# Performance work log

Hardware: AMD Instinct MI355X
Metric: run time of the kernel (lower is better)

## Reference

```python
"""Hybrid conditioned decoder trunk: DEPTH residual layers over all SEQ positions.

Even layers: one combined input projection whose columns are split between
  mixer A (chunked causal gMLP spatial gating, 8 groups x 128 channels) and
  mixer B (Conformer conv module: GLU -> causal depthwise conv(31) -> LayerNorm -> swish,
  1024 channels = 8 channel groups x 128); outputs concatenated -> one output projection.
Odd layers: multi-head latent attention (low-rank q and kv, decoupled shared rotary key,
  per-head QK RMS-norm), block-causal softmax over 128-query blocks.
Every layer: adaLN (shift/scale/gate from conditioning c) around pre-RMSNorm for the mixer
and for the squared-ReLU channel MLP.

Inputs: x (BATCH, SEQ, D_MODEL), c (BATCH, D_MODEL), stacked per-layer weights.
Output: (BATCH, SEQ, D_MODEL).
"""
import jax, jax.numpy as jnp
from jax import lax

D_MODEL = 2048
BATCH = 4
SEQ = 4096
DEPTH = 4

N_EVEN = (DEPTH + 1) // 2
N_ODD = DEPTH // 2
EPS = 1e-6
D_FF = 4 * D_MODEL
GROUP_DIM = 128
D_A = D_MODEL // 2
D_B = D_MODEL - D_A
N_A_GROUPS = D_A // GROUP_DIM
CHUNK = 128
CONV_WIDTH = 31
D_AB_IN = 2 * D_A + 2 * D_B
N_HEADS = 16
Q_RANK = 512
KV_RANK = 512
NOPE_DIM = 128
ROPE_DIM = 64
V_DIM = 128
QK_DIM = NOPE_DIM + ROPE_DIM
D_MLA_IN = Q_RANK + KV_RANK + ROPE_DIM
ROPE_THETA = 10000.0
Q_BLOCK = 128
ATTN_SCALE = QK_DIM ** -0.5


def _rms(x, g):
    xf = x.astype(jnp.float32)
    y = xf * lax.rsqrt(jnp.mean(xf * xf, axis=-1, keepdims=True) + EPS)
    return (y * g.astype(jnp.float32)).astype(x.dtype)


def _layernorm(x, g, b):
    xf = x.astype(jnp.float32)
    mu = jnp.mean(xf, axis=-1, keepdims=True)
    var = jnp.mean(jnp.square(xf - mu), axis=-1, keepdims=True)
    y = (xf - mu) * lax.rsqrt(var + EPS)
    return (y * g.astype(jnp.float32) + b.astype(jnp.float32)).astype(x.dtype)


def _modulate(h, shift, scale):
    return h * (1 + scale[:, None, :]) + shift[:, None, :]


def _spatial_gating(u, v, v_norm_g, w_s, b_s):
    bsz, s, _ = u.shape
    shp = (bsz, s // CHUNK, CHUNK, N_A_GROUPS, GROUP_DIM)
    v = _rms(v.reshape(shp), v_norm_g)
    mask = jnp.tril(jnp.ones((CHUNK, CHUNK), dtype=w_s.dtype))
    mixed = jnp.einsum('gts,bnsgd->bntgd', w_s * mask, v) + b_s.T[None, None, :, :, None]
    return (u.reshape(shp) * mixed).reshape(bsz, s, D_A)


def _conformer_conv(a, g, conv_w, conv_b, ln_g, ln_b):
    y = a * jax.nn.sigmoid(g)
    y = lax.conv_general_dilated(y, conv_w[:, None, :], window_strides=(1,),
                                 padding=[(CONV_WIDTH - 1, 0)],
                                 dimension_numbers=('NWC', 'WIO', 'NWC'),
                                 feature_group_count=D_B) + conv_b
    return jax.nn.silu(_layernorm(y, ln_g, ln_b))


def _even_mixer(h, w_in, sgu_norm_g, sgu_w, sgu_b, conv_w, conv_b, ln_g, ln_b, w_out):
    proj = h @ w_in
    u, v, a, g = jnp.split(proj, [D_A, 2 * D_A, 2 * D_A + D_B], axis=-1)
    out_a = _spatial_gating(jax.nn.gelu(u), jax.nn.gelu(v), sgu_norm_g, sgu_w, sgu_b)
    out_b = _conformer_conv(a, g, conv_w, conv_b, ln_g, ln_b)
    return jnp.concatenate([out_a, out_b], axis=-1) @ w_out


def _rope_tables(s):
    pos = jnp.arange(s, dtype=jnp.float32)
    inv = ROPE_THETA ** (-jnp.arange(0, ROPE_DIM, 2, dtype=jnp.float32) / ROPE_DIM)
    ang = pos[:, None] * inv[None, :]
    return jnp.cos(ang), jnp.sin(ang)


def _apply_rope(x, cos, sin):
    xf = x.astype(jnp.float32)
    x1, x2 = jnp.split(xf, 2, axis=-1)
    return jnp.concatenate([x1 * cos - x2 * sin, x1 * sin + x2 * cos], axis=-1).astype(x.dtype)


def _segment_head_norm(t, g):
    return jnp.concatenate([_rms(t[..., :NOPE_DIM], g[:NOPE_DIM]),
                            _rms(t[..., NOPE_DIM:], g[NOPE_DIM:])], axis=-1)


def _block_causal_attention(q_nope, q_rope, k_nope, k_rope, v):
    s = q_nope.shape[1]
    outs = []
    for i in range(s // Q_BLOCK):
        q0, q1 = i * Q_BLOCK, (i + 1) * Q_BLOCK
        sc = (jnp.einsum('bqhd,bkhd->bhqk', q_nope[:, q0:q1], k_nope[:, :q1])
              + jnp.einsum('bqhr,bkr->bhqk', q_rope[:, q0:q1], k_rope[:, :q1]))
        sc = sc.astype(jnp.float32) * ATTN_SCALE
        qi = q0 + jnp.arange(Q_BLOCK)
        ki = jnp.arange(q1)
        sc = jnp.where(ki[None, :] <= qi[:, None], sc, -jnp.inf)
        p = jax.nn.softmax(sc, axis=-1).astype(v.dtype)
        outs.append(jnp.einsum('bhqk,bkhd->bqhd', p, v[:, :q1]))
    return jnp.concatenate(outs, axis=1)


def _mla_mixer(h, w_in, q_norm_g, kv_norm_g, w_uq, w_ukv, q_head_g, k_head_g, w_out):
    bsz, s, _ = h.shape
    proj = h @ w_in
    c_q, c_kv, k_rope = jnp.split(proj, [Q_RANK, Q_RANK + KV_RANK], axis=-1)
    q = (_rms(c_q, q_norm_g) @ w_uq).reshape(bsz, s, N_HEADS, QK_DIM)
    kv = (_rms(c_kv, kv_norm_g) @ w_ukv).reshape(bsz, s, N_HEADS, NOPE_DIM + V_DIM)
    k_nope, v = jnp.split(kv, [NOPE_DIM], axis=-1)
    q = _segment_head_norm(q, q_head_g)
    k_nope = _rms(k_nope, k_head_g[:NOPE_DIM])
    k_rope = _rms(k_rope, k_head_g[NOPE_DIM:])
    cos, sin = _rope_tables(s)
    q_rope = _apply_rope(q[..., NOPE_DIM:], cos[:, None, :], sin[:, None, :])
    k_rope = _apply_rope(k_rope, cos, sin)
    o = _block_causal_attention(q[..., :NOPE_DIM], q_rope, k_nope, k_rope, v)
    return o.reshape(bsz, s, N_HEADS * V_DIM) @ w_out


def setup_inputs(seed: int = 0) -> dict:
    key = jax.random.key(seed)
    ks = jax.random.split(key, 32)
    f = jnp.float32
    nrm = lambda k, shp, sc: jax.random.normal(k, shp, f) * sc
    d = D_MODEL
    return {
        "x": nrm(ks[0], (BATCH, SEQ, d), 1.0),
        "c": nrm(ks[1], (BATCH, d), 1.0),
        "norm1_g": 1.0 + nrm(ks[2], (DEPTH, d), 0.02),
        "norm2_g": 1.0 + nrm(ks[3], (DEPTH, d), 0.02),
        "ada_w": nrm(ks[4], (DEPTH, d, 6 * d), 0.5 * d ** -0.5),
        "ada_b": nrm(ks[5], (DEPTH, 6 * d), 0.01),
        "mlp_w1": nrm(ks[6], (DEPTH, d, D_FF), d ** -0.5),
        "mlp_w2": nrm(ks[7], (DEPTH, D_FF, d), D_FF ** -0.5),
        "ab_w_in": nrm(ks[8], (N_EVEN, d, D_AB_IN), d ** -0.5),
        "sgu_norm_g": 1.0 + nrm(ks[9], (N_EVEN, N_A_GROUPS, GROUP_DIM), 0.02),
        "sgu_w": nrm(ks[10], (N_EVEN, N_A_GROUPS, CHUNK, CHUNK), CHUNK ** -0.5),
        "sgu_b": 1.0 + nrm(ks[11], (N_EVEN, N_A_GROUPS, CHUNK), 0.02),
        "conv_w": nrm(ks[12], (N_EVEN, CONV_WIDTH, D_B), CONV_WIDTH ** -0.5),
        "conv_b": nrm(ks[13], (N_EVEN, D_B), 0.01),
        "conv_ln_g": 1.0 + nrm(ks[14], (N_EVEN, D_B), 0.02),
        "conv_ln_b": nrm(ks[15], (N_EVEN, D_B), 0.01),
        "ab_w_out": nrm(ks[16], (N_EVEN, D_A + D_B, d), (D_A + D_B) ** -0.5),
        "mla_w_in": nrm(ks[17], (N_ODD, d, D_MLA_IN), d ** -0.5),
        "mla_q_norm_g": 1.0 + nrm(ks[18], (N_ODD, Q_RANK), 0.02),
        "mla_kv_norm_g": 1.0 + nrm(ks[19], (N_ODD, KV_RANK), 0.02),
        "mla_w_uq": nrm(ks[20], (N_ODD, Q_RANK, N_HEADS * QK_DIM), Q_RANK ** -0.5),
        "mla_w_ukv": nrm(ks[21], (N_ODD, KV_RANK, N_HEADS * (NOPE_DIM + V_DIM)), KV_RANK ** -0.5),
        "mla_q_head_g": 1.0 + nrm(ks[22], (N_ODD, QK_DIM), 0.02),
        "mla_k_head_g": 1.0 + nrm(ks[23], (N_ODD, QK_DIM), 0.02),
        "mla_w_out": nrm(ks[24], (N_ODD, N_HEADS * V_DIM, d), (N_HEADS * V_DIM) ** -0.5),
    }


def reference(x, c, norm1_g, norm2_g, ada_w, ada_b, mlp_w1, mlp_w2,
              ab_w_in, sgu_norm_g, sgu_w, sgu_b, conv_w, conv_b, conv_ln_g, conv_ln_b, ab_w_out,
              mla_w_in, mla_q_norm_g, mla_kv_norm_g, mla_w_uq, mla_w_ukv,
              mla_q_head_g, mla_k_head_g, mla_w_out):
    c_act = jax.nn.silu(c.astype(x.dtype))
    for l in range(DEPTH):
        mod = c_act @ ada_w[l] + ada_b[l]
        shift1, scale1, gate1, shift2, scale2, gate2 = jnp.split(mod, 6, axis=-1)
        h = _modulate(_rms(x, norm1_g[l]), shift1, scale1)
        if l % 2 == 0:
            e = l // 2
            mix = _even_mixer(h, ab_w_in[e], sgu_norm_g[e], sgu_w[e], sgu_b[e], conv_w[e],
                              conv_b[e], conv_ln_g[e], conv_ln_b[e], ab_w_out[e])
        else:
            o = l // 2
            mix = _mla_mixer(h, mla_w_in[o], mla_q_norm_g[o], mla_kv_norm_g[o], mla_w_uq[o],
                             mla_w_ukv[o], mla_q_head_g[o], mla_k_head_g[o], mla_w_out[o])
        x = x + gate1[:, None, :] * mix
        h = _modulate(_rms(x, norm2_g[l]), shift2, scale2)
        x = x + gate2[:, None, :] * (jnp.square(jax.nn.relu(h @ mlp_w1[l])) @ mlp_w2[l])
    return x
```

## Files before the change

kernel.hip:

```cpp
#include <hip/hip_runtime.h>
#include <cstdio>
#include <cstdint>
#include <cstring>

#define GEMM_REPS 1
#ifndef MEGA
#define MEGA 1
#endif

constexpr int D = 2048, NB = 4, SEQ = 4096, M = NB * SEQ, DEPTH = 4, DFF = 8192;
constexpr int DA = 1024, NG = 8, GD = 128, CONVW = 31, DABIN = 4096;
constexpr int NH = 16, QR = 512, KVR = 512, NOPE = 128, ROPE = 64, VD = 128, QKD = 192, DMLAIN = 1088, DMLAINP = 1280;
constexpr float EPS = 1e-6f;
constexpr float QSCALE = 0.07216878364870322f * 1.4426950408889634f;

constexpr size_t MiB = 1u << 20;
constexpr size_t WS_CTL = 0, CTL_ZERO_BYTES = 2 * MiB;
constexpr size_t WS_MOD = 2 * MiB, WS_ROPE = 3 * MiB, WS_MODP = 4 * MiB;
constexpr size_t WS_WT = 32 * MiB;
constexpr size_t WT_ABIN = 0, WT_ABOUT = WT_ABIN + (size_t)2 * DABIN * D, WT_MLAIN = WT_ABOUT + (size_t)2 * D * D,
                 WT_UQ = WT_MLAIN + (size_t)2 * DMLAINP * D, WT_UKV = WT_UQ + (size_t)2 * NH * QKD * QR,
                 WT_MLAOUT = WT_UKV + (size_t)2 * 4096 * KVR, WT_W1 = WT_MLAOUT + (size_t)2 * D * D,
                 WT_W2 = WT_W1 + (size_t)DEPTH * DFF * D, WT_END = WT_W2 + (size_t)DEPTH * DFF * D;
static_assert(WS_WT + WT_END * 2 <= 384 * MiB, "weights fit");
// ... 677 lines not shown
    LAS float* vl = (LAS float*)lds; LAS float* wl = (LAS float*)(lds + 65536);
    const bf16* U = ws_bf(p, WS_U); const bf16* VN = ws_bf(p, WS_VN); bf16* AB = ws_bf(p, WS_AB);
    for (int unit = blockIdx.x; unit < NB * (SEQ / 128) * NG; unit += gridDim.x) {
        const int g = unit % NG, row0 = (unit / NG) * 128;
        const float* w = p.sgu_w + ((size_t)e * NG + g) * 128 * 128; const float* bs = p.sgu_b + ((size_t)e * NG + g) * 128;
        for (int i = tid; i < 128 * 128; i += 512) { const int s = i >> 7, d = i & 127; vl[i] = bf2f(VN[(size_t)(row0 + s) * DA + g * GD + d]);
            const int t = i >> 7, ss = i & 127; wl[i] = (ss <= t) ? w[i] : 0.f; }
        __syncthreads();
        const int d = tid & 127, tq = tid >> 7;
        for (int i = 0; i < 32; ++i) { const int t = tq + 4 * i; float acc = 0.f;
            for (int s = 0; s <= t; ++s) acc += wl[t * 128 + s] * vl[s * 128 + d];
            const float mixed = acc + bs[t];
            const size_t ro = (size_t)(row0 + t);
            AB[ro * D + g * GD + d] = (bf16)f2bf(bf2f(U[ro * DA + g * GD + d]) * mixed); }
        __syncthreads();
    }
}

__device__ __forceinline__ void ph_conv_naive(CP p, int e) {
    const int gt = blockIdx.x * 512 + tidx(), NT = gridDim.x * 512;
    const bf16* Y = ws_bf(p, WS_Y); float* Z = ws_f32(p, WS_Z);
    const float* cw = p.conv_w + (size_t)e * CONVW * DA; const float* cb = p.conv_b + (size_t)e * DA;
    for (int idx = gt; idx < M * (DA / 2); idx += NT) {
        const int row = idx / (DA / 2), ch = (idx % (DA / 2)) * 2, t = row % SEQ;
        float a0 = cb[ch], a1 = cb[ch + 1];
        for (int j = 0; j < CONVW; ++j) { const int tt = t - (CONVW - 1) + j;
            if (tt >= 0) { const unsigned y = *(const unsigned*)(Y + (size_t)(row - (CONVW - 1) + j) * DA + ch);
                a0 += cw[j * DA + ch] * bf_lo(y); a1 += cw[j * DA + ch + 1] * bf_hi(y); } }
        *(f32x2*)(Z + (size_t)row * DA + ch) = (f32x2){a0, a1};
    }
}
__device__ __forceinline__ void ph_convln(CP p, int e) {
    const int lane = tidx() & 63, gw = blockIdx.x * 8 + (tidx() >> 6), NGW = gridDim.x * 8;
    const bf16* Z = ws_bf(p, WS_Z); bf16* AB = ws_bf(p, WS_AB);
    const float* lg = p.conv_ln_g + (size_t)e * DA; const float* lb = p.conv_ln_b + (size_t)e * DA;
    f32x4 Gv[4], Bv[4];
#pragma unroll
    for (int j = 0; j < 2; ++j)
#pragma unroll
        for (int q = 0; q < 2; ++q) { const int col = 8 * lane + 512 * j + 4 * q; Gv[2 * j + q] = *(const f32x4*)(lg + col); Bv[2 * j + q] = *(const f32x4*)(lb + col); }
    const int per = (M + NGW - 1) / NGW, r_lo = gw * per, r_hi = (r_lo + per < M) ? r_lo + per : M;
    for (int row = r_lo; row < r_hi; ++row) {
        const u32x4* zr = (const u32x4*)(Z + (size_t)row * DA) + lane; f32x4 v[4]; float s = 0.f;
#pragma unroll
        for (int j = 0; j < 2; ++j) { const u32x4 w = zr[64 * j]; v[2 * j] = (f32x4){bf_lo(w.x), bf_hi(w.x), bf_lo(w.y), bf_hi(w.y)}; v[2 * j + 1] = (f32x4){bf_lo(w.z), bf_hi(w.z), bf_lo(w.w), bf_hi(w.w)}; }
#pragma unroll
        for (int j = 0; j < 4; ++j) s += (v[j].x + v[j].y) + (v[j].z + v[j].w);
        const float mean = wave_sum(s) * (1.0f / DA); float q = 0.f;
#pragma unroll
        for (int j = 0; j < 4; ++j) { v[j] = v[j] - mean; q += (v[j].x * v[j].x + v[j].y * v[j].y) + (v[j].z * v[j].z + v[j].w * v[j].w); }
        const float rstd = 1.0f / sqrtf(wave_sum(q) * (1.0f / DA) + EPS);
        u32x4* o = (u32x4*)(AB + (size_t)row * D + DA) + lane;
#pragma unroll
        for (int j = 0; j < 2; ++j) { u32x4 w;
#pragma unroll
            for (int qq = 0; qq < 2; ++qq) { f32x4 y = v[2 * j + qq] * rstd * Gv[2 * j + qq] + Bv[2 * j + qq]; y.x *= sigmoidf_(y.x); y.y *= sigmoidf_(y.y); y.z *= sigmoidf_(y.z); y.w *= sigmoidf_(y.w);
                if (qq == 0) { w.x = pk2(y.x, y.y); w.y = pk2(y.z, y.w); } else { w.z = pk2(y.x, y.y); w.w = pk2(y.z, y.w); } }
            o[64 * j] = w; }
    }
}

__device__ __forceinline__ void ph_mla_mid(CP p, int o) {
    const int lane = tidx() & 63, gw = blockIdx.x * 8 + (tidx() >> 6), NGW = gridDim.x * 8;
    bf16* CQ = ws_bf(p, WS_CQ); bf16* CKV = ws_bf(p, WS_CKV);
    const float* gq = p.mla_q_norm_g + (size_t)o * QR + lane * 8; const float* gkv = p.mla_kv_norm_g + (size_t)o * KVR + lane * 8;
    const f32x4 gq0 = *(const f32x4*)gq, gq1 = *(const f32x4*)(gq + 4), gk0 = *(const f32x4*)gkv, gk1 = *(const f32x4*)(gkv + 4);
    const int per = (M + NGW - 1) / NGW, r_lo = gw * per, r_hi = (r_lo + per < M) ? r_lo + per : M;
    for (int row = r_lo; row < r_hi; ++row) {
#pragma unroll
        for (int part = 0; part < 2; ++part) {
            bf16* ptr = (part ? CKV : CQ) + (size_t)row * QR + lane * 8;
            const u32x4 v = *(const u32x4*)ptr;
            float f[8] = {bf_lo(v.x), bf_hi(v.x), bf_lo(v.y), bf_hi(v.y), bf_lo(v.z), bf_hi(v.z), bf_lo(v.w), bf_hi(v.w)};
            float ss = 0.f;
#pragma unroll
            for (int j = 0; j < 8; ++j) ss += f[j] * f[j];
            const float rr = 1.0f / sqrtf(wave_sum(ss) * (1.0f / QR) + EPS);
            const f32x4 g0 = part ? gk0 : gq0, g1 = part ? gk1 : gq1;
            u32x4 o4; o4.x = pk2(f[0] * rr * g0.x, f[1] * rr * g0.y); o4.y = pk2(f[2] * rr * g0.z, f[3] * rr * g0.w); o4.z = pk2(f[4] * rr * g1.x, f[5] * rr * g1.y); o4.w = pk2(f[6] * rr * g1.z, f[7] * rr * g1.w);
            *(u32x4*)ptr = o4;
        }
    }
}
__device__ __forceinline__ void kr_post(CP p, int o, int r0) {
    const int lane = tidx() & 63, wv = tidx() >> 6;
    bf16* KR = ws_bf(p, WS_KR); const float* rope = ws_f32(p, WS_ROPE);
    const float krg = (p.mla_k_head_g + (size_t)o * QKD)[NOPE + lane];
    constexpr int NR = 8;
    for (int g = 0; g < 4; ++g) { const int row = r0 + 32 * wv + NR * g;
        float kv[NR], cs[NR], sn[NR];
#pragma unroll
        for (int i = 0; i < NR; ++i) { const int pos = (row + i) % SEQ; kv[i] = bf2f(KR[(size_t)(row + i) * ROPE + lane]); cs[i] = rope[pos * 64 + (lane & 31)]; sn[i] = rope[pos * 64 + 32 + (lane & 31)]; }
#pragma unroll
        for (int i = 0; i < NR; ++i) {
            const float rrk = 1.0f / sqrtf(wave_sum(kv[i] * kv[i]) * (1.0f / ROPE) + EPS);
            const float vn = kv[i] * rrk * krg, partner = __shfl_xor(vn, 32);
            const float outv = (lane < 32) ? (vn * cs[i] - partner * sn[i]) : (partner * sn[i] + vn * cs[i]);
            KR[(size_t)(row + i) * ROPE + lane] = (bf16)f2bf(outv); }
    }
}
__device__ __forceinline__ void ph_k_norm(CP p, int o) {
    const int lane = tidx() & 63, gw = blockIdx.x * 8 + (tidx() >> 6), NGW = gridDim.x * 8;
    bf16* KR = ws_bf(p, WS_KR); const float* rope = ws_f32(p, WS_ROPE);
    const float krg = (p.mla_k_head_g + (size_t)o * QKD)[NOPE + lane];
    const int per = (M + NGW - 1) / NGW, r_lo = gw * per, r_hi = (r_lo + per < M) ? r_lo + per : M;
    constexpr int NR = 8;
    for (int row = r_lo; row < r_hi; row += NR) {
        float kv[NR], cs[NR], sn[NR];
#pragma unroll
        for (int i = 0; i < NR; ++i) { const int rr = (row + i < r_hi) ? row + i : r_hi - 1, pos = rr % SEQ;
            kv[i] = bf2f(KR[(size_t)rr * ROPE + lane]); cs[i] = rope[pos * 64 + (lane & 31)]; sn[i] = rope[pos * 64 + 32 + (lane & 31)]; }
#pragma unroll
        for (int i = 0; i < NR; ++i) if (row + i < r_hi) {
            const float rrk = 1.0f / sqrtf(wave_sum(kv[i] * kv[i]) * (1.0f / ROPE) + EPS);
            const float vn = kv[i] * rrk * krg, partner = __shfl_xor(vn, 32);
            const float outv = (lane < 32) ? (vn * cs[i] - partner * sn[i]) : (partner * sn[i] + vn * cs[i]);
            KR[(size_t)(row + i) * ROPE + lane] = (bf16)f2bf(outv); }
    }
}
__device__ __forceinline__ void ph_attn_naive(CP p, LAS unsigned char* lds) {
    const int lane = tidx() & 63, wave = tidx() >> 6, gw = blockIdx.x * 8 + wave, NGW = gridDim.x * 8;
    const bf16* Q = ws_bf(p, WS_Q); const bf16* KN = ws_bf(p, WS_KN); const bf16* KR = ws_bf(p, WS_KR); const bf16* V = ws_bf(p, WS_V); bf16* O = ws_bf(p, WS_O);
    LAS float* ql = (LAS float*)lds + wave * 192;
    for (int idx = gw; idx < NB * NH * SEQ; idx += NGW) {
        const int bh = idx / SEQ, qq = idx % SEQ, q = (bh & 1) ? (SEQ - 1 - qq) : qq, b = bh / NH, h = bh % NH;
        const size_t rowq = (size_t)b * SEQ + q;
        const bf16* qp = Q + (rowq * NH + h) * QKD;
        ql[lane] = bf2f(qp[lane]); ql[64 + lane] = bf2f(qp[64 + lane]); ql[128 + lane] = bf2f(qp[128 + lane]);
        asm volatile("s_waitcnt lgkmcnt(0)" ::: "memory");
        float mrun = -1e30f, lrun = 0.f, o0 = 0.f, o1 = 0.f;
        for (int kc = 0; kc <= q; kc += 64) {
            const int key = kc + lane; const size_t rowk = (size_t)b * SEQ + key;
            float s = 0.f;
            const u32x4* kn = (const u32x4*)(KN + rowk * D + h * NOPE);
#pragma unroll 4
            for (int c = 0; c < 16; ++c) { const u32x4 w = kn[c]; const LAS float* qv = ql + c * 8;
                s += qv[0] * bf_lo(w.x) + qv[1] * bf_hi(w.x) + qv[2] * bf_lo(w.y) + qv[3] * bf_hi(w.y) + qv[4] * bf_lo(w.z) + qv[5] * bf_hi(w.z) + qv[6] * bf_lo(w.w) + qv[7] * bf_hi(w.w); }
            const u32x4* kr = (const u32x4*)(KR + rowk * ROPE);
#pragma unroll 4
            for (int c = 0; c < 8; ++c) { const u32x4 w = kr[c]; const LAS float* qv = ql + 128 + c * 8;
                s += qv[0] * bf_lo(w.x) + qv[1] * bf_hi(w.x) + qv[2] * bf_lo(w.y) + qv[3] * bf_hi(w.y) + qv[4] * bf_lo(w.z) + qv[5] * bf_hi(w.z) + qv[6] * bf_lo(w.w) + qv[7] * bf_hi(w.w); }
            if (key > q) s = -__builtin_inff();
            const float mnew = fmaxf(mrun, wave_max(s));
            const float pr = __builtin_amdgcn_exp2f(s - mnew), alpha = __builtin_amdgcn_exp2f(mrun - mnew);
            lrun = lrun * alpha + wave_sum(pr); o0 *= alpha; o1 *= alpha; mrun = mnew;
            const bf16* vp = V + ((size_t)b * SEQ + kc) * D + h * VD + lane * 2;
#pragma unroll 8
            for (int kk = 0; kk < 64; ++kk) { const float pk = __builtin_bit_cast(float, __builtin_amdgcn_readlane(__builtin_bit_cast(int, pr), kk));
                const unsigned w = *(const unsigned*)(vp + (size_t)kk * D); o0 += pk * bf_lo(w); o1 += pk * bf_hi(w); }
        }
        const float il = 1.0f / lrun;
        *(unsigned*)(O + rowq * D + h * VD + lane * 2) = pk2(o0 * il, o1 * il);
    }
}

typedef float f32x16 __attribute__((ext_vector_type(16)));
constexpr int AT_KPITCH = 400, AT_VPITCH = 144;
constexpr int AT_KBUF = 64 * AT_KPITCH, AT_VBUF = 128 * AT_VPITCH;
constexpr int AT_K0 = 0, AT_V0 = 2 * AT_KBUF;
#ifndef AT_PRIO_MODE
#define AT_PRIO_MODE 1
#endif
#if AT_PRIO_MODE == 1
#define AT_PRIO(x) __builtin_amdgcn_s_setprio(x)
#else
#define AT_PRIO(x) do {} while (0)
#endif
#ifndef AT_VDEPTH
#define AT_VDEPTH 3
#endif
#ifndef AT_KDEPTH
#define AT_KDEPTH 3
#endif
constexpr float AT_THR = 8.0f;

__device__ __forceinline__ float half_max(float x) {
    float a = x, b = x;
    asm volatile("s_nop 1\n\tv_permlane32_swap_b32 %0, %1" : "+v"(a), "+v"(b));
    return fmaxf(a, b); }
__device__ __forceinline__ float half_sum(float x) { return x + __shfl_xor(x, 32); }

template <bool FAST> __device__ __forceinline__ void attn_unit(const bf16* Q, const bf16* KN, const bf16* KR, const bf16* VT, bf16* O, const float* qhg_in, const float* rope_in, const float* msq_in, LAS unsigned char* lds, int b, int h, int qb, int tid) {
    const float* qhg = qhg_in; const float* rope = rope_in; const float* msq = msq_in; asm volatile("" : "+s"(qhg), "+s"(rope), "+s"(msq));
// ... 156 lines not shown
            const u32x2 ev = {cvtpk(o[d][8 * gp + 0] * il, o[d][8 * gp + 1] * il), cvtpk(o[d][8 * gp + 2] * il, o[d][8 * gp + 3] * il)};
            const u32x2 od = {cvtpk(o[d][8 * gp + 4] * il, o[d][8 * gp + 5] * il), cvtpk(o[d][8 * gp + 6] * il, o[d][8 * gp + 7] * il)};
            const u32x2 snd = hi ? ev : od;
            const u32x2 rcv = {(unsigned)__shfl_xor((int)snd.x, 32), (unsigned)__shfl_xor((int)snd.y, 32)};
            const u32x4 wv = hi ? (u32x4){rcv.x, rcv.y, od.x, od.y} : (u32x4){ev.x, ev.y, rcv.x, rcv.y};
            *(u32x4*)(op + 32 * d + 16 * gp) = wv;
        }
}

__device__ __forceinline__ void ph_attn(CP p, int oidx, LAS unsigned char* lds) {
    const int tid = tidx(); const float* qhg = p.mla_q_head_g + (size_t)oidx * QKD; const float* rope = ws_f32(p, WS_ROPE); const float* msq = ws_f32(p, WS_MSQ);
    const int G = gridDim.x, bx = blockIdx.x, vcu = (G % 8 == 0) ? (bx % 8) * (G / 8) + bx / 8 : bx;
    const bf16* Q = ws_bf(p, WS_Q); const bf16* KN = ws_bf(p, WS_KN); const bf16* KR = ws_bf(p, WS_KR); const bf16* VT = ws_bf(p, WS_VT); bf16* O = ws_bf(p, WS_O);
    const float* khg = p.mla_k_head_g + (size_t)oidx * QKD; const int ln = tid & 63;
    const float g1 = wave_max(fmaxf(fabsf(khg[ln] * qhg[ln]), fabsf(khg[ln + 64] * qhg[ln + 64]))), g2q = wave_max(fabsf(qhg[NOPE + ln])), g2k = wave_max(fabsf(khg[NOPE + ln]));
    const float sbound = QSCALE * (128.f * g1 + 64.f * g2q * g2k);
    const bool fast = __builtin_amdgcn_readfirstlane((int)(sbound < 96.f)) != 0;
    for (int item = vcu; item < NB * NH * 8; item += G) {
        const int bh = item >> 3, s = item & 7, b = bh / NH, h = bh % NH;
        for (int u = 0; u < 2; ++u) { int qb = u ? s : 15 - s; asm volatile("" : "+s"(qb));
            if (fast) attn_unit<true>(Q, KN, KR, VT, O, qhg, rope, msq, lds, b, h, qb, tid); else attn_unit<false>(Q, KN, KR, VT, O, qhg, rope, msq, lds, b, h, qb, tid); }
    }
}

constexpr int SG_PITCH = 272;
__device__ __forceinline__ void ph_sgu(CP p, int e, LAS unsigned char* lds) {
    const int tid = tidx(), lane = tid & 63, w = __builtin_amdgcn_readfirstlane(tid >> 6), fr = lane & 15, fq = lane >> 4;
    LAS unsigned char* Wl = lds; LAS unsigned char* Vl = lds + 128 * SG_PITCH; LAS float* rl = (LAS float*)(lds + 2 * 128 * SG_PITCH);
    const bf16* Gb = ws_bf(p, WS_U); bf16* AB = ws_bf(p, WS_AB);
    const int G = gridDim.x;
    for (int unit = blockIdx.x; unit < NB * (SEQ / 128) * NG; unit += G) {
        const int g = unit % NG, row0 = (unit / NG) * 128;
        __syncthreads();
        {
            const int s = tid >> 2, d0 = (tid & 3) * 32; const bf16* vsrc = Gb + (size_t)(row0 + s) * D + DA + g * GD + d0; float ss = 0.f;
#pragma unroll
            for (int c = 0; c < 4; ++c) { const u32x4 v = *(const u32x4*)(vsrc + 8 * c); const unsigned vv[4] = {v.x, v.y, v.z, v.w};
#pragma unroll
                for (int j = 0; j < 4; ++j) { const float a = bf_lo(vv[j]), b = bf_hi(vv[j]); ss += a * a + b * b;
                    *(LAS bf16*)(Vl + (d0 + 8 * c + 2 * j) * SG_PITCH + s * 2) = (bf16)(vv[j] & 0xffffu); *(LAS bf16*)(Vl + (d0 + 8 * c + 2 * j + 1) * SG_PITCH + s * 2) = (bf16)(vv[j] >> 16); } }
            ss += __shfl_xor(ss, 1); ss += __shfl_xor(ss, 2);
            if ((tid & 3) == 0) rl[s] = 1.0f / sqrtf(ss * (1.0f / GD) + EPS);
        }
        __syncthreads();
        {
            const int t = tid >> 2, s0 = (tid & 3) * 32; const float* wsrc = p.sgu_w + (((size_t)e * NG + g) * 128 + t) * 128 + s0;
#pragma unroll
            for (int c = 0; c < 4; ++c) { const f32x4 a = *(const f32x4*)(wsrc + 8 * c), b = *(const f32x4*)(wsrc + 8 * c + 4); const int s = s0 + 8 * c;
                const f32x4 ra = *(const LAS f32x4*)(rl + s), rb = *(const LAS f32x4*)(rl + s + 4);
                u32x4 o; o.x = pk2(s + 0 <= t ? a.x * ra.x : 0.f, s + 1 <= t ? a.y * ra.y : 0.f); o.y = pk2(s + 2 <= t ? a.z * ra.z : 0.f, s + 3 <= t ? a.w * ra.w : 0.f);
                o.z = pk2(s + 4 <= t ? b.x * rb.x : 0.f, s + 5 <= t ? b.y * rb.y : 0.f); o.w = pk2(s + 6 <= t ? b.z * rb.z : 0.f, s + 7 <= t ? b.w * rb.w : 0.f);
                *(LAS u32x4*)(Wl + t * SG_PITCH + s * 2) = o; }
        }
        __syncthreads();
        f32x4 acc[8];
#pragma unroll
        for (int db = 0; db < 8; ++db) acc[db] = (f32x4){0.f, 0.f, 0.f, 0.f};
        const int nks = (16 * w + 15) / 32 + 1;
        for (int ks = 0; ks < nks; ++ks) {
            const bf16x8 wf = *(const LAS bf16x8*)(Wl + (16 * w + fr) * SG_PITCH + (32 * ks + 8 * fq) * 2);
#pragma unroll
            for (int db = 0; db < 8; ++db) { const bf16x8 vf = *(const LAS bf16x8*)(Vl + (16 * db + fr) * SG_PITCH + (32 * ks + 8 * fq) * 2);
                acc[db] = __builtin_amdgcn_mfma_f32_16x16x32_bf16(vf, wf, acc[db], 0, 0, 0); }
        }
        const int t = 16 * w + fr; const float bs = p.sgu_b[((size_t)e * NG + g) * 128 + t];
        const float* gn = p.sgu_norm_g + (size_t)e * DA + g * GD;
        const size_t ro = (size_t)(row0 + t);
#pragma unroll
        for (int pq = 0; pq < 4; ++pq) {
            const f32x4 gg0 = *(const f32x4*)(gn + 32 * pq + 4 * fq), gg1 = *(const f32x4*)(gn + 32 * pq + 16 + 4 * fq);
            const f32x4 m0 = gg0 * acc[2 * pq] + bs, m1 = gg1 * acc[2 * pq + 1] + bs;
            const bool odd = (fq & 1) != 0; const f32x4 snd = odd ? m0 : m1; f32x4 rcv;
#pragma unroll
            for (int i = 0; i < 4; ++i) rcv[i] = __shfl_xor(snd[i], 16);
            const f32x4 lo = odd ? rcv : m0, hi4 = odd ? m1 : rcv;
            const int d = 16 * (2 * pq + (odd ? 1 : 0)) + 4 * (fq & 2);
            const u32x4 u = *(const u32x4*)(Gb + ro * D + g * GD + d);
            const u32x4 o = {pk2(bf_lo(u.x) * lo[0], bf_hi(u.x) * lo[1]), pk2(bf_lo(u.y) * lo[2], bf_hi(u.y) * lo[3]), pk2(bf_lo(u.z) * hi4[0], bf_hi(u.z) * hi4[1]), pk2(bf_lo(u.w) * hi4[2], bf_hi(u.w) * hi4[3])};
            *(u32x4*)(AB + ro * D + g * GD + d) = o; }
    }
}

__device__ __forceinline__ void ph_conv(CP p, int e, LAS unsigned char* lds) {
    const int tid = tidx();
    const bf16* Y = ws_bf(p, WS_Y); bf16* Z = ws_bf(p, WS_Z);
    const float* cw = p.conv_w + (size_t)e * CONVW * DA + 2 * tid; const f32x2 cb = *(const f32x2*)(p.conv_b + (size_t)e * DA + 2 * tid);
    f32x2 wv[CONVW];
#pragma unroll
    for (int j = 0; j < CONVW; ++j) wv[j] = *(const f32x2*)(cw + (size_t)j * DA);
    for (int unit = blockIdx.x; unit < M / 32; unit += gridDim.x) {
        const int row0 = unit * 32, t0 = row0 % SEQ;
        __syncthreads();
        for (int c = tid; c < 62 * 128; c += 512) { const int i = c >> 7, part = c & 127; const int tt = t0 - 30 + i;
            u32x4 v = {0u, 0u, 0u, 0u}; if (tt >= 0) v = *(const u32x4*)(Y + (size_t)(row0 - 30 + i) * DA + part * 8);
            *(LAS u32x4*)(lds + i * 2048 + part * 16) = v; }
        __syncthreads();
#pragma unroll 1
        for (int ob = 0; ob < 4; ++ob) {
            f32x2 win[38];
#pragma unroll
            for (int i = 0; i < 38; ++i) { const unsigned y = *(const LAS unsigned*)(lds + (8 * ob + i) * 2048 + tid * 4); win[i] = (f32x2){bf_lo(y), bf_hi(y)}; }
#pragma unroll
            for (int o = 0; o < 8; ++o) { f32x2 a = cb;
#pragma unroll
                for (int j = 0; j < CONVW; ++j) a += wv[j] * win[o + j];
                *(unsigned*)(Z + (size_t)(row0 + 8 * ob + o) * DA + 2 * tid) = pk2(a.x, a.y); }
        }
    }
}

#ifndef GEMM_REPS
#define GEMM_REPS 1
#endif
#ifndef WGM_DEF
#define WGM_DEF 4
#endif
#ifndef WGM_W1
#define WGM_W1 WGM_DEF
#endif
#ifndef WGM_W2
#define WGM_W2 8
#endif
#ifndef WGM_N2K
#define WGM_N2K WGM_DEF
#endif
#ifndef WGM_ABIN
#define WGM_ABIN 2
#endif
template <class Epi> __device__ __forceinline__ void run_gemm(LAS unsigned char* lds, const bf16* A, const bf16* Bt, int Mr, int N, int K, const Epi& E0, float* scratch = nullptr, int wgm = WGM_DEF) {
    pg8::Gemm g{A, Bt, Mr, N, K}; pg8::StaticOrder S; S.init(Mr, N, (int)gridDim.x, (int)blockIdx.x, wgm);
    Epi E = E0;
    if (scratch) E.redirect(scratch);
    pg8::gemm_phase<Epi, pg8::StaticOrder, PG8_ALIGN, PG8_SP2>(lds, g, S, E);
}

struct SubsetOrder : pg8::StaticOrder {
    bool active;
    __device__ void init2(int Mr, int N, int first, int count) { const int c = (int)blockIdx.x - first; active = (c >= 0 && c < count); init(Mr, N, count, active ? c : 0); }
    __device__ bool next(int i, pg8::Unit& u) const { return active && pg8::StaticOrder::next(i, u); }
};
template <class Epi> __device__ __forceinline__ void run_gemm_sub(LAS unsigned char* lds, const bf16* A, const bf16* Bt, int Mr, int N, int K, const Epi& E, int first, int count) {
    pg8::Gemm g{A, Bt, Mr, N, K}; SubsetOrder S; S.init2(Mr, N, first, count);
    pg8::gemm_phase<Epi, SubsetOrder, PG8_ALIGN, PG8_SP2>(lds, g, S, E);
}
constexpr int MLP_SPLIT = 2;
enum Phase { PH_PRO = 0, PH_MODFIN, PH_NORM1, PH_NORM2, PH_G_ABIN, PH_EVEN_POST, PH_SGU_CONV, PH_CONVLN, PH_G_ABOUT, PH_G_MLAIN, PH_MLA_MID, PH_G_QKV, PH_K_NORM, PH_ATTN, PH_G_MLAOUT, PH_G_W1, PH_G_W2 };

template <int PH> __device__ __forceinline__ void run_phase(CP p, int l, LAS unsigned char* lds, int rep = 0, int half = 0) {
    const int e = l >> 1;
    const float* xcur = (l == 0) ? p.x : ws_f32(p, WS_X);
    const float* mod = ws_f32(p, WS_MOD) + (size_t)l * NB * 6 * D;
    if constexpr (PH == PH_PRO) ph_prologue(p, lds);
    if constexpr (PH == PH_MODFIN) ph_modfin(p);
    if constexpr (PH == PH_NORM1) ph_norm(p, l, 0, p.x, (l == 0) ? nullptr : ws_bf(p, WS_X));
    if constexpr (PH == PH_NORM2) ph_norm(p, l, 1, p.x, ws_bf(p, WS_X));
    if constexpr (PH == PH_G_ABIN) { pg8::EpiEvenIn E{ws_bf(p, WS_U), ws_bf(p, WS_Y)}; run_gemm(lds, ws_bf(p, WS_H), ws_wt(p, WT_ABIN) + (size_t)e * DABIN * D, M, DABIN, D, E, nullptr, WGM_ABIN); }
    if constexpr (PH == PH_EVEN_POST) ph_even_post(p, e);
    if constexpr (PH == PH_SGU_CONV) { ph_sgu(p, e, lds); ph_conv(p, e, lds); }
    if constexpr (PH == PH_CONVLN) ph_convln(p, e);
    if constexpr (PH == PH_G_ABOUT) {
        const bf16* A = ws_bf(p, WS_AB); const bf16* Bt = ws_wt(p, WT_ABOUT) + (size_t)e * D * D; float* scr = rep ? ws_f32(p, WS_RAW) : nullptr;
        if (l == 0) { pg8::EpiResidB<true, false> E{p.x, ws_bf(p, WS_X), mod + 2 * D, D, 6 * D, SEQ}; run_gemm(lds, A, Bt, M, D, D, E, scr, WGM_N2K); }
        else { pg8::EpiResidB<false, false> E{ws_bf(p, WS_X), ws_bf(p, WS_X), mod + 2 * D, D, 6 * D, SEQ}; run_gemm(lds, A, Bt, M, D, D, E, scr, WGM_N2K); } }
    if constexpr (PH == PH_G_MLAIN) { pg8::EpiBf16SplitSsq E{ws_bf(p, WS_CQ), QR, QR, (size_t)(WS_CKV - WS_CQ) / 2, ws_f32(p, WS_MSQ)}; run_gemm(lds, ws_bf(p, WS_H), ws_wt(p, WT_MLAIN) + (size_t)e * DMLAINP * D, M, 2 * QR, D, E); }
    if constexpr (PH == PH_MLA_MID) ph_mla_mid(p, e);
    if constexpr (PH == PH_G_QKV) {
        const int G = (int)gridDim.x, nkr = G / 4;
        { pg8::EpiFirst64 E{ws_bf(p, WS_KR)}; run_gemm_sub(lds, ws_bf(p, WS_H), ws_wt(p, WT_MLAIN) + (size_t)e * DMLAINP * D + (size_t)2 * QR * D, M, 256, D, E, 0, nkr); }
        if ((int)blockIdx.x < nkr) {
            SubsetOrder S; S.init2(M, 256, 0, nkr); pg8::Unit u;
            for (int i = 0; S.next(i, u); ++i) kr_post(*kparams(), e, u.pm * 256);
            __syncthreads(); }
        { pg8::EpiBf16Plain E{ws_bf(p, WS_Q), NH * QKD}; run_gemm_sub(lds, ws_bf(p, WS_CQ), ws_wt(p, WT_UQ) + (size_t)e * NH * QKD * QR, M, NH * QKD, QR, E, nkr, G - nkr); }
        { pg8::EpiKNorm E{ws_bf(p, WS_KN), D, p.mla_k_head_g + (size_t)e * QKD, p.mla_q_head_g + (size_t)e * QKD, (LAS float*)(lds + LDS_SPARE), ws_f32(p, WS_MSQ)}; run_gemm(lds, ws_bf(p, WS_CKV), ws_wt(p, WT_UKV) + (size_t)e * 4096 * KVR, M, D, KVR, E); }
        { pg8::EpiVtScale E{ws_bf(p, WS_VT), M, ws_f32(p, WS_MSQ)}; run_gemm(lds, ws_wt(p, WT_UKV) + (size_t)e * 4096 * KVR + (size_t)2048 * KVR, ws_bf(p, WS_CKV), 2048, M, KVR, E); }
    }
    if constexpr (PH == PH_K_NORM) ph_k_norm(p, e);
    if constexpr (PH == PH_ATTN) ph_attn(p, e, lds);
    if constexpr (PH == PH_G_MLAOUT) { pg8::EpiResidB<false, false> E{ws_bf(p, WS_X), ws_bf(p, WS_X), mod + 2 * D, D, 6 * D, SEQ}; run_gemm(lds, ws_bf(p, WS_O), ws_wt(p, WT_MLAOUT) + (size_t)e * D * D, M, D, D, E, rep ? ws_f32(p, WS_RAW) : nullptr, WGM_N2K); }
    if constexpr (PH == PH_G_W1) { const size_t r0 = (size_t)half * (M / MLP_SPLIT);
        pg8::EpiRelu2 E{ws_bf(p, WS_HID) + r0 * DFF, DFF}; run_gemm(lds, ws_bf(p, WS_H) + r0 * D, ws_wt(p, WT_W1) + (size_t)l * DFF * D, M / MLP_SPLIT, DFF, D, E, nullptr, WGM_W1); }
    if constexpr (PH == PH_G_W2) { const size_t r0 = (size_t)half * (M / MLP_SPLIT);
        const bf16* A = ws_bf(p, WS_HID) + r0 * DFF; const bf16* Bt = ws_wt(p, WT_W2) + (size_t)l * D * DFF; const float* gt = mod + 5 * D + (size_t)(r0 / SEQ) * 6 * D; float* scr = rep ? ws_f32(p, WS_RAW) : nullptr;
        if (l == DEPTH - 1) { pg8::EpiResidB<false, true> E{ws_bf(p, WS_X) + r0 * D, p.out + r0 * D, gt, D, 6 * D, SEQ}; run_gemm(lds, A, Bt, M / MLP_SPLIT, D, DFF, E, scr, WGM_W2); }
        else { pg8::EpiResidB<false, false> E{ws_bf(p, WS_X) + r0 * D, ws_bf(p, WS_X) + r0 * D, gt, D, 6 * D, SEQ}; run_gemm(lds, A, Bt, M / MLP_SPLIT, D, DFF, E, scr, WGM_W2); } }
}

template <int PH> __global__ void __launch_bounds__(512, 2) k_phase(Params p, int l, int pad) {
    extern __shared__ __attribute__((aligned(16))) unsigned char lds_raw[];
    run_phase<PH>(*kparams(), l, (LAS unsigned char*)lds_raw);
}


__global__ void __launch_bounds__(512, 2) k_mega(Params p) {
    extern __shared__ __attribute__((aligned(16))) unsigned char lds_raw[];
    LAS unsigned char* lds = (LAS unsigned char*)lds_raw;
    volatile LAS unsigned* misc = (volatile LAS unsigned*)(lds + LDS_MISC);
    if (tidx() < 32) misc[tidx()] = 0u;
    __syncthreads();
    XcdBarrier bar = xcd_barrier_post((unsigned*)(kparams()->ws + WS_CTL) + CW_BAR, misc + 8);
#define GB() xcd_barrier(bar)
    run_phase<PH_PRO>(*kparams(), 0, lds); GB();
    run_phase<PH_MODFIN>(*kparams(), 0, lds); GB();
#pragma unroll
    for (int l = 0; l < DEPTH; ++l) {
        run_phase<PH_NORM1>(*kparams(), l, lds); GB();
        if ((l & 1) == 0) {
            run_phase<PH_G_ABIN>(*kparams(), l, lds); GB();
            run_phase<PH_SGU_CONV>(*kparams(), l, lds); GB();
            run_phase<PH_CONVLN>(*kparams(), l, lds); GB();
            run_phase<PH_G_ABOUT>(*kparams(), l, lds); GB();
        } else {
            run_phase<PH_G_MLAIN>(*kparams(), l, lds); GB();
            run_phase<PH_G_QKV>(*kparams(), l, lds); GB();
            run_phase<PH_ATTN>(*kparams(), l, lds); GB();
            run_phase<PH_G_MLAOUT>(*kparams(), l, lds); GB();
        }
        run_phase<PH_NORM2>(*kparams(), l, lds); GB();
        for (int hf = 0; hf < MLP_SPLIT; ++hf) {
            run_phase<PH_G_W1>(*kparams(), l, lds, 0, hf); GB();
            run_phase<PH_G_W2>(*kparams(), l, lds, 0, hf);
            if (hf == MLP_SPLIT - 1 && l != DEPTH - 1) GB();
        }
    }
#undef GB
}

template <int PH> static void launch_phase(const Params& p, int l, hipStream_t stream) {
    static bool attr_set = false;
    if (!attr_set) { (void)hipFuncSetAttribute((const void*)k_phase<PH>, hipFuncAttributeMaxDynamicSharedMemorySize, LDS_BYTES); attr_set = true; }
    hipLaunchKernelGGL(k_phase<PH>, dim3(256), dim3(512), LDS_BYTES, stream, p, l, 0);
}

extern "C" void kernel_launch(void* const* d_in, const int* in_sizes, int n_in, void* d_out, int out_size, void* d_ws, size_t ws_size, hipStream_t stream) {
    if (n_in != 25 || ws_size < WS_END) { fprintf(stderr, "kernel_launch: unexpected n_in %d / ws_size %zu (need %zu)\n", n_in, ws_size, (size_t)WS_END); return; }
    Params p; memset(&p, 0, sizeof(p));
    const float** pp = (const float**)&p;
    for (int i = 0; i < 25; ++i) pp[i] = (const float*)d_in[i];
    p.out = (float*)d_out; p.ws = (unsigned char*)d_ws;
    (void)hipMemsetAsync((char*)d_ws + WS_CTL + (size_t)CW_BAR * 4, 0, (size_t)XCD_BAR_WORDS * 4, stream);
#if MEGA
    static int grid = 0;
    if (!grid) {
        int dev = 0, cus = 0;
        (void)hipGetDevice(&dev); (void)hipDeviceGetAttribute(&cus, hipDeviceAttributeMultiprocessorCount, dev);
        (void)hipFuncSetAttribute((const void*)k_mega, hipFuncAttributeMaxDynamicSharedMemorySize, LDS_BYTES);
        grid = cus > 0 ? cus : 256;
    }
    hipLaunchKernelGGL(k_mega, dim3(grid), dim3(512), LDS_BYTES, stream, p);
#else
    launch_phase<PH_PRO>(p, 0, stream);
    launch_phase<PH_MODFIN>(p, 0, stream);
    for (int l = 0; l < DEPTH; ++l) {
        launch_phase<PH_NORM1>(p, l, stream);
        if ((l & 1) == 0) {
            launch_phase<PH_G_ABIN>(p, l, stream);
            launch_phase<PH_SGU_CONV>(p, l, stream);
            launch_phase<PH_CONVLN>(p, l, stream);
            launch_phase<PH_G_ABOUT>(p, l, stream);
        } else {
            launch_phase<PH_G_MLAIN>(p, l, stream);
            launch_phase<PH_G_QKV>(p, l, stream);
            launch_phase<PH_ATTN>(p, l, stream);
            launch_phase<PH_G_MLAOUT>(p, l, stream);
        }
        launch_phase<PH_NORM2>(p, l, stream);
        launch_phase<PH_G_W1>(p, l, stream);
        launch_phase<PH_G_W2>(p, l, stream);
    }
#endif
}
```

Measured before the change: 6.508 ms.

## Fuse conv LayerNorm+swish into depthwise conv phase; move rotary key norm to separate phase

The depthwise conv phase now stages its 8-row output block in LDS and applies LayerNorm and swish per row with one wave per row, writing straight into the AB buffer. This removes the separate CONVLN phase, its grid barrier, and the Z round trip through global memory. The rotary-key norm that ran inside the QKV phase on a subset of blocks is replaced by a standalone K_NORM phase with its own grid barrier. That adds one barrier per odd layer but takes the serial kr_post work off the QKV GEMM path. The conv loop also gains two extra __syncthreads per output block.

```diff
diff --git a/kernel.hip b/kernel.hip
--- a/kernel.hip
+++ b/kernel.hip
@@ -783,23 +783,6 @@
         }
     }
 }
-__device__ __forceinline__ void kr_post(CP p, int o, int r0) {
-    const int lane = tidx() & 63, wv = tidx() >> 6;
-    bf16* KR = ws_bf(p, WS_KR); const float* rope = ws_f32(p, WS_ROPE);
-    const float krg = (p.mla_k_head_g + (size_t)o * QKD)[NOPE + lane];
-    constexpr int NR = 8;
-    for (int g = 0; g < 4; ++g) { const int row = r0 + 32 * wv + NR * g;
-        float kv[NR], cs[NR], sn[NR];
-#pragma unroll
-        for (int i = 0; i < NR; ++i) { const int pos = (row + i) % SEQ; kv[i] = bf2f(KR[(size_t)(row + i) * ROPE + lane]); cs[i] = rope[pos * 64 + (lane & 31)]; sn[i] = rope[pos * 64 + 32 + (lane & 31)]; }
-#pragma unroll
-        for (int i = 0; i < NR; ++i) {
-            const float rrk = 1.0f / sqrtf(wave_sum(kv[i] * kv[i]) * (1.0f / ROPE) + EPS);
-            const float vn = kv[i] * rrk * krg, partner = __shfl_xor(vn, 32);
-            const float outv = (lane < 32) ? (vn * cs[i] - partner * sn[i]) : (partner * sn[i] + vn * cs[i]);
-            KR[(size_t)(row + i) * ROPE + lane] = (bf16)f2bf(outv); }
-    }
-}
 __device__ __forceinline__ void ph_k_norm(CP p, int o) {
     const int lane = tidx() & 63, gw = blockIdx.x * 8 + (tidx() >> 6), NGW = gridDim.x * 8;
     bf16* KR = ws_bf(p, WS_KR); const float* rope = ws_f32(p, WS_ROPE);
@@ -1122,12 +1105,20 @@
 }
 
 __device__ __forceinline__ void ph_conv(CP p, int e, LAS unsigned char* lds) {
-    const int tid = tidx();
-    const bf16* Y = ws_bf(p, WS_Y); bf16* Z = ws_bf(p, WS_Z);
+    const int tid = tidx(), lane = tid & 63, wvi = tid >> 6;
+    const bf16* Y = ws_bf(p, WS_Y); bf16* AB = ws_bf(p, WS_AB);
     const float* cw = p.conv_w + (size_t)e * CONVW * DA + 2 * tid; const f32x2 cb = *(const f32x2*)(p.conv_b + (size_t)e * DA + 2 * tid);
     f32x2 wv[CONVW];
 #pragma unroll
     for (int j = 0; j < CONVW; ++j) wv[j] = *(const f32x2*)(cw + (size_t)j * DA);
+    const float* lg = p.conv_ln_g + (size_t)e * DA; const float* lb = p.conv_ln_b + (size_t)e * DA;
+    f32x4 Gv[4], Bv[4];
+#pragma unroll
+    for (int j = 0; j < 2; ++j)
+#pragma unroll
+        for (int q = 0; q < 2; ++q) { const int col = 8 * lane + 512 * j + 4 * q; Gv[2 * j + q] = *(const f32x4*)(lg + col); Bv[2 * j + q] = *(const f32x4*)(lb + col); }
+    LAS unsigned char* zbuf = lds + 62 * 2048;
+    static_assert(62 * 2048 + 8 * 2048 <= LDS_MISC, "conv output block fits below the barrier words");
     for (int unit = blockIdx.x; unit < M / 32; unit += gridDim.x) {
         const int row0 = unit * 32, t0 = row0 % SEQ;
         __syncthreads();
@@ -1137,14 +1128,37 @@
         __syncthreads();
 #pragma unroll 1
         for (int ob = 0; ob < 4; ++ob) {
-            f32x2 win[38];
-#pragma unroll
-            for (int i = 0; i < 38; ++i) { const unsigned y = *(const LAS unsigned*)(lds + (8 * ob + i) * 2048 + tid * 4); win[i] = (f32x2){bf_lo(y), bf_hi(y)}; }
-#pragma unroll
-            for (int o = 0; o < 8; ++o) { f32x2 a = cb;
-#pragma unroll
-                for (int j = 0; j < CONVW; ++j) a += wv[j] * win[o + j];
-                *(unsigned*)(Z + (size_t)(row0 + 8 * ob + o) * DA + 2 * tid) = pk2(a.x, a.y); }
+            unsigned zo[8];
+            {   f32x2 win[38];
+#pragma unroll
+                for (int i = 0; i < 38; ++i) { const unsigned y = *(const LAS unsigned*)(lds + (8 * ob + i) * 2048 + tid * 4); win[i] = (f32x2){bf_lo(y), bf_hi(y)}; }
+#pragma unroll
+                for (int o = 0; o < 8; ++o) { f32x2 a = cb;
+#pragma unroll
+                    for (int j = 0; j < CONVW; ++j) a += wv[j] * win[o + j];
+                    zo[o] = pk2(a.x, a.y); } }
+            __syncthreads();
+#pragma unroll
+            for (int o = 0; o < 8; ++o) *(LAS unsigned*)(zbuf + o * 2048 + tid * 4) = zo[o];
+            __syncthreads();
+            {
+                const LAS u32x4* zr = (const LAS u32x4*)(zbuf + wvi * 2048) + lane; f32x4 v[4]; float s = 0.f;
+#pragma unroll
+                for (int j = 0; j < 2; ++j) { const u32x4 w = zr[64 * j]; v[2 * j] = (f32x4){bf_lo(w.x), bf_hi(w.x), bf_lo(w.y), bf_hi(w.y)}; v[2 * j + 1] = (f32x4){bf_lo(w.z), bf_hi(w.z), bf_lo(w.w), bf_hi(w.w)}; }
+#pragma unroll
+                for (int j = 0; j < 4; ++j) s += (v[j].x + v[j].y) + (v[j].z + v[j].w);
+                const float mean = wave_sum(s) * (1.0f / DA); float q = 0.f;
+#pragma unroll
+                for (int j = 0; j < 4; ++j) { v[j] = v[j] - mean; q += (v[j].x * v[j].x + v[j].y * v[j].y) + (v[j].z * v[j].z + v[j].w * v[j].w); }
+                const float rstd = 1.0f / sqrtf(wave_sum(q) * (1.0f / DA) + EPS);
+                u32x4* o = (u32x4*)(AB + (size_t)(row0 + 8 * ob + wvi) * D + DA) + lane;
+#pragma unroll
+                for (int j = 0; j < 2; ++j) { u32x4 w;
+#pragma unroll
+                    for (int qq = 0; qq < 2; ++qq) { f32x4 y = v[2 * j + qq] * rstd * Gv[2 * j + qq] + Bv[2 * j + qq]; y.x *= sigmoidf_(y.x); y.y *= sigmoidf_(y.y); y.z *= sigmoidf_(y.z); y.w *= sigmoidf_(y.w);
+                        if (qq == 0) { w.x = pk2(y.x, y.y); w.y = pk2(y.z, y.w); } else { w.z = pk2(y.x, y.y); w.w = pk2(y.z, y.w); } }
+                    o[64 * j] = w; }
+            }
         }
     }
 }
@@ -1207,10 +1221,6 @@
     if constexpr (PH == PH_G_QKV) {
         const int G = (int)gridDim.x, nkr = G / 4;
         { pg8::EpiFirst64 E{ws_bf(p, WS_KR)}; run_gemm_sub(lds, ws_bf(p, WS_H), ws_wt(p, WT_MLAIN) + (size_t)e * DMLAINP * D + (size_t)2 * QR * D, M, 256, D, E, 0, nkr); }
-        if ((int)blockIdx.x < nkr) {
-            SubsetOrder S; S.init2(M, 256, 0, nkr); pg8::Unit u;
-            for (int i = 0; S.next(i, u); ++i) kr_post(*kparams(), e, u.pm * 256);
-            __syncthreads(); }
         { pg8::EpiBf16Plain E{ws_bf(p, WS_Q), NH * QKD}; run_gemm_sub(lds, ws_bf(p, WS_CQ), ws_wt(p, WT_UQ) + (size_t)e * NH * QKD * QR, M, NH * QKD, QR, E, nkr, G - nkr); }
         { pg8::EpiKNorm E{ws_bf(p, WS_KN), D, p.mla_k_head_g + (size_t)e * QKD, p.mla_q_head_g + (size_t)e * QKD, (LAS float*)(lds + LDS_SPARE), ws_f32(p, WS_MSQ)}; run_gemm(lds, ws_bf(p, WS_CKV), ws_wt(p, WT_UKV) + (size_t)e * 4096 * KVR, M, D, KVR, E); }
         { pg8::EpiVtScale E{ws_bf(p, WS_VT), M, ws_f32(p, WS_MSQ)}; run_gemm(lds, ws_wt(p, WT_UKV) + (size_t)e * 4096 * KVR + (size_t)2048 * KVR, ws_bf(p, WS_CKV), 2048, M, KVR, E); }
@@ -1248,11 +1258,11 @@
         if ((l & 1) == 0) {
             run_phase<PH_G_ABIN>(*kparams(), l, lds); GB();
             run_phase<PH_SGU_CONV>(*kparams(), l, lds); GB();
-            run_phase<PH_CONVLN>(*kparams(), l, lds); GB();
             run_phase<PH_G_ABOUT>(*kparams(), l, lds); GB();
         } else {
             run_phase<PH_G_MLAIN>(*kparams(), l, lds); GB();
             run_phase<PH_G_QKV>(*kparams(), l, lds); GB();
+            run_phase<PH_K_NORM>(*kparams(), l, lds); GB();
             run_phase<PH_ATTN>(*kparams(), l, lds); GB();
             run_phase<PH_G_MLAOUT>(*kparams(), l, lds); GB();
         }
@@ -1296,11 +1306,11 @@
         if ((l & 1) == 0) {
             launch_phase<PH_G_ABIN>(p, l, stream);
             launch_phase<PH_SGU_CONV>(p, l, stream);
-            launch_phase<PH_CONVLN>(p, l, stream);
             launch_phase<PH_G_ABOUT>(p, l, stream);
         } else {
             launch_phase<PH_G_MLAIN>(p, l, stream);
             launch_phase<PH_G_QKV>(p, l, stream);
+            launch_phase<PH_K_NORM>(p, l, stream);
             launch_phase<PH_ATTN>(p, l, stream);
             launch_phase<PH_G_MLAOUT>(p, l, stream);
         }
```

New measurement: 6.497 ms, median of 2. About the same (-0.2%).
